# Kernel optimization log

Measured on AMD Instinct MI355X. Metric: run time of the kernel, lower is better.

The kernel has to match this reference:

```python
import jax, jax.numpy as jnp
from jax import lax
import numpy as np

D_MODEL = 2048
BATCH = 4
SEQ = 4096
DEPTH = 4
DEC_BATCH = 8
DEC_SEQ = 16

CHUNK = 64
MA_HEADS = 8
MA_HEAD_DIM = 256
MA_WIDTH = MA_HEADS * MA_HEAD_DIM
CONV_W = 4
HB_HEADS = 16
HB_KEY_DIM = 128
HB_VAL_DIM = 128
HB_WIDTH = HB_HEADS * HB_KEY_DIM
HB_VWIDTH = HB_HEADS * HB_VAL_DIM
D_FF = 4 * D_MODEL
N_IN = 4 * MA_WIDTH + 2 * HB_WIDTH + 2 * HB_VWIDTH + 2 * D_MODEL + 2 * MA_HEADS
EPS = 1e-6
NEG = -1e30


def rmsnorm(x, g):
    xf = x.astype(jnp.float32)
    y = xf * lax.rsqrt(jnp.mean(xf * xf, axis=-1, keepdims=True) + EPS)
    return (y * g.astype(jnp.float32)).astype(x.dtype)


def head_rmsnorm(h, g):
    y = h * lax.rsqrt(jnp.mean(h * h, axis=-1, keepdims=True) + EPS)
    return y.reshape(h.shape[:2] + (-1,)) * g.astype(jnp.float32)


def to_chunks(a, L):
    B, T = a.shape[:2]
    return jnp.swapaxes(a.reshape((B, T // L, L) + a.shape[2:]), 0, 1)


def from_chunks(a):
    a = jnp.swapaxes(a, 0, 1)
    return a.reshape((a.shape[0], a.shape[1] * a.shape[2]) + a.shape[3:])


def causal_dwconv(buf, u, w, b):
    full = jnp.concatenate([buf.astype(jnp.float32), u], axis=1)
    T = u.shape[1]
    wf = w.astype(jnp.float32)
    y = b.astype(jnp.float32) + full[:, 0:T] * wf[0]
    for j in range(1, CONV_W):
        y = y + full[:, j:j + T] * wf[j]
    return y, full[:, -(CONV_W - 1):]


def mlstm_step(carry, inp):
    c_mat, n_vec, m_run = carry
    q, k, v, ig, lf = inp
    L = q.shape[1]
    mask = jnp.tril(jnp.ones((L, L), dtype=bool))
    b = jnp.swapaxes(jnp.cumsum(lf, axis=1), 1, 2)
    igt = jnp.swapaxes(ig, 1, 2)
    log_d = jnp.where(mask, b[..., :, None] - b[..., None, :] + igt[..., None, :], NEG)
    log_inter = b + m_run[..., None]
    m_t = jnp.maximum(log_inter, jnp.max(log_d, axis=-1))
    d = jnp.exp(log_d - m_t[..., None])
    w_inter = jnp.exp(log_inter - m_t)
    s = jnp.einsum('blhd,bshd->bhls', q, k) * d
    num = (jnp.einsum('bhls,bshv->blhv', s, v)
           + jnp.swapaxes(w_inter, 1, 2)[..., None] * jnp.einsum('blhd,bhdv->blhv', q, c_mat))
    qn = jnp.sum(s, axis=-1) + w_inter * jnp.einsum('blhd,bhd->bhl', q, n_vec)
    denom = jnp.maximum(jnp.abs(qn), jnp.exp(-m_t))
    h = num / jnp.swapaxes(denom, 1, 2)[..., None]
    w_last = jnp.swapaxes(d[..., -1, :], 1, 2)[..., None]
    decay = w_inter[..., -1]
    c_new = decay[..., None, None] * c_mat + jnp.einsum('bshd,bshv->bhdv', k * w_last, v)
    n_new = decay[..., None] * n_vec + jnp.sum(k * w_last, axis=1)
    return (c_new, n_new, m_t[..., -1]), h


def mlstm_scan(q, k, v, ig, lf, c0, n0, m0):
    L = min(CHUNK, q.shape[1])
    xs = (to_chunks(q, L), to_chunks(k, L), to_chunks(v, L), to_chunks(ig, L), to_chunks(lf, L))
    init = (c0.astype(jnp.float32), n0.astype(jnp.float32), m0.astype(jnp.float32))
    (c1, n1, m1), h = lax.scan(mlstm_step, init, xs)
    return from_chunks(h), c1, n1, m1


def hgrn_step(s_mat, inp):
    q, k, v, lf = inp
    L = q.shape[1]
    mask = jnp.tril(jnp.ones((L, L), dtype=bool))[:, :, None, None]
    b = jnp.cumsum(lf, axis=1)
    decay = jnp.exp(jnp.where(mask, b[:, :, None] - b[:, None, :], NEG))
    a = jnp.einsum('btshd,bshd->bhts', decay * q[:, :, None], k)
    o = jnp.einsum('bhts,bshv->bthv', a, v) + jnp.einsum('bthd,bhdv->bthv', q * jnp.exp(b), s_mat)
    b_last = b[:, -1]
    s_new = (jnp.exp(b_last)[..., None] * s_mat
             + jnp.einsum('bshd,bshv->bhdv', k * jnp.exp(b_last[:, None] - b), v))
    return s_new, o


def hgrn_scan(q, k, v, lf, s0):
    L = min(CHUNK, q.shape[1])
    xs = (to_chunks(q, L), to_chunks(k, L), to_chunks(v, L), to_chunks(lf, L))
    s1, o = lax.scan(hgrn_step, s0.astype(jnp.float32), xs)
    return from_chunks(o), s1


def mixer_block(h, conv_buf, c0, n0, m0, s0, lb, w_in, b_in, conv_w, conv_b,
                ma_norm, hb_norm, w_br_a, w_br_b, w_o):
    B, T, _ = h.shape
    dt = h.dtype
    z = (h @ w_in + b_in).astype(jnp.float32)
    cuts = [int(i) for i in np.cumsum([2 * MA_WIDTH, MA_WIDTH, MA_WIDTH, HB_WIDTH, HB_WIDTH,
                                      HB_VWIDTH, HB_VWIDTH, D_MODEL, D_MODEL, MA_HEADS])]
    qk_a, v_a, o_a, q_b, f_b, i_b, og_b, g_a, g_b, ig_a, fg_a = jnp.split(z, cuts, axis=-1)
    qk_a, new_buf = causal_dwconv(conv_buf, qk_a, conv_w, conv_b)
    q_a, k_a = jnp.split(jax.nn.silu(qk_a), 2, axis=-1)
    q_a = q_a.reshape(B, T, MA_HEADS, MA_HEAD_DIM)
    k_a = k_a.reshape(B, T, MA_HEADS, MA_HEAD_DIM) * (MA_HEAD_DIM ** -0.5)
    v_a = v_a.reshape(B, T, MA_HEADS, MA_HEAD_DIM)
    h_a, c1, n1, m1 = mlstm_scan(q_a, k_a, v_a, ig_a, jax.nn.log_sigmoid(fg_a), c0, n0, m0)
    y_a = head_rmsnorm(h_a, ma_norm) * jax.nn.sigmoid(o_a)
    lb = lb.astype(jnp.float32)
    f_gate = lb + (1.0 - lb) * jax.nn.sigmoid(f_b)
    log_f = jnp.log(f_gate)
    k_b = (1.0 - lb) * jax.nn.sigmoid(-f_b)
    q_b = jax.nn.silu(q_b)
    hshape = (B, T, HB_HEADS, HB_KEY_DIM)
    h_b, s1 = hgrn_scan(q_b.reshape(hshape), k_b.reshape(hshape),
                        i_b.reshape(B, T, HB_HEADS, HB_VAL_DIM), log_f.reshape(hshape), s0)
    y_b = head_rmsnorm(h_b, hb_norm) * jax.nn.sigmoid(og_b)
    merged = (jax.nn.sigmoid(g_a) * (y_a.astype(dt) @ w_br_a)
              + jax.nn.sigmoid(g_b) * (y_b.astype(dt) @ w_br_b))
    out = merged.astype(dt) @ w_o
    return out, new_buf, c1, n1, m1, s1


def trunk(x, c, conv_c, st_c, st_n, st_m, st_s, lb_all, ada_w, ada_b, norm1_g, norm2_g,
          w_in, b_in, conv_w, conv_b, ma_norm, hb_norm, w_br_a, w_br_b, w_o, w_up, w_down, final_g):
    cs = jax.nn.silu(c)
    bufs, cms, nvs, mrs, sms = [], [], [], [], []
    for l in range(DEPTH):
        mod = (cs @ ada_w[l] + ada_b[l])[:, None, :]
        sh1, sc1, g1, sh2, sc2, g2 = jnp.split(mod, 6, axis=-1)
        h = rmsnorm(x, norm1_g[l]) * (1 + sc1) + sh1
        out, buf, c1, n1, m1, s1 = mixer_block(h, conv_c[l], st_c[l], st_n[l], st_m[l], st_s[l], lb_all[l],
                                               w_in[l], b_in[l], conv_w[l], conv_b[l], ma_norm[l], hb_norm[l],
                                               w_br_a[l], w_br_b[l], w_o[l])
        x = x + (g1 * out).astype(x.dtype)
        h = rmsnorm(x, norm2_g[l]) * (1 + sc2) + sh2
        u = jnp.square(jax.nn.relu(h @ w_up[l]))
        x = x + (g2 * (u @ w_down[l])).astype(x.dtype)
        bufs.append(buf); cms.append(c1); nvs.append(n1); mrs.append(m1); sms.append(s1)
    y = rmsnorm(x, final_g)
    return y, jnp.stack(bufs), jnp.stack(cms), jnp.stack(nvs), jnp.stack(mrs), jnp.stack(sms)


def setup_inputs(seed: int = 0) -> dict:
    key = jax.random.key(seed)
    ks = jax.random.split(key, 32)
    f32 = jnp.float32

    def nrm(k, shape, s):
        return jax.random.normal(k, shape, f32) * s

    D = D_MODEL
    b_in = nrm(ks[13], (DEPTH, N_IN), 0.02)
    fg_off = jax.random.uniform(ks[14], (DEPTH, MA_HEADS), f32, minval=3.0, maxval=6.0)
    b_in = b_in.at[:, N_IN - MA_HEADS:].add(fg_off)
    return {
        'x_prompt': nrm(ks[0], (BATCH, SEQ, D), 1.0),
        'x_sample': nrm(ks[1], (DEC_BATCH, DEC_SEQ, D), 1.0),
        'cache_conv': nrm(ks[2], (DEPTH, DEC_BATCH, CONV_W - 1, 2 * MA_WIDTH), 1.0),
        'state_mlstm_C': nrm(ks[3], (DEPTH, DEC_BATCH, MA_HEADS, MA_HEAD_DIM, MA_HEAD_DIM), 0.1),
        'state_mlstm_n': nrm(ks[4], (DEPTH, DEC_BATCH, MA_HEADS, MA_HEAD_DIM), 0.1),
        'state_mlstm_m': nrm(ks[5], (DEPTH, DEC_BATCH, MA_HEADS), 1.0),
        'state_hgrn': nrm(ks[6], (DEPTH, DEC_BATCH, HB_HEADS, HB_KEY_DIM, HB_VAL_DIM), 0.3),
        'c_prompt': nrm(ks[7], (BATCH, D), 1.0),
        'c_sample': nrm(ks[8], (DEC_BATCH, D), 1.0),
        'ada_w': nrm(ks[9], (DEPTH, D, 6 * D), 0.5 * D ** -0.5),
        'ada_b': nrm(ks[10], (DEPTH, 6 * D), 0.02),
        'norm1_g': 1.0 + nrm(ks[11], (DEPTH, D), 0.02),
        'norm2_g': 1.0 + nrm(ks[12], (DEPTH, D), 0.02),
        'w_in': nrm(ks[15], (DEPTH, D, N_IN), D ** -0.5),
        'b_in': b_in,
        'conv_w': nrm(ks[16], (DEPTH, CONV_W, 2 * MA_WIDTH), 0.5),
        'conv_b': nrm(ks[17], (DEPTH, 2 * MA_WIDTH), 0.02),
        'ma_norm': 1.0 + nrm(ks[18], (DEPTH, MA_WIDTH), 0.02),
        'hgrn_lb_raw': nrm(ks[19], (DEPTH, HB_WIDTH), 1.0),
        'hb_norm': 1.0 + nrm(ks[20], (DEPTH, HB_VWIDTH), 0.02),
        'w_br_a': nrm(ks[21], (DEPTH, MA_WIDTH, D), MA_WIDTH ** -0.5),
        'w_br_b': nrm(ks[22], (DEPTH, HB_VWIDTH, D), HB_VWIDTH ** -0.5),
        'w_o': nrm(ks[23], (DEPTH, D, D), D ** -0.5),
        'w_up': nrm(ks[24], (DEPTH, D, D_FF), D ** -0.5),
        'w_down': nrm(ks[25], (DEPTH, D_FF, D), D_FF ** -0.5),
        'final_g': 1.0 + nrm(ks[26], (D,), 0.02),
    }


def reference(x_prompt, x_sample, cache_conv, state_mlstm_C, state_mlstm_n, state_mlstm_m, state_hgrn,
              c_prompt, c_sample, ada_w, ada_b, norm1_g, norm2_g, w_in, b_in, conv_w, conv_b, ma_norm,
              hgrn_lb_raw, hb_norm, w_br_a, w_br_b, w_o, w_up, w_down, final_g):
    lb_sm = jax.nn.softmax(hgrn_lb_raw.astype(jnp.float32), axis=0)
    lb_all = jnp.cumsum(lb_sm, axis=0) - lb_sm[0]
    weights = (ada_w, ada_b, norm1_g, norm2_g, w_in, b_in, conv_w, conv_b, ma_norm, hb_norm,
               w_br_a, w_br_b, w_o, w_up, w_down, final_g)
    bp = x_prompt.shape[0]
    f32 = jnp.float32
    z_conv = jnp.zeros((DEPTH, bp, CONV_W - 1, 2 * MA_WIDTH), f32)
    z_c = jnp.zeros((DEPTH, bp, MA_HEADS, MA_HEAD_DIM, MA_HEAD_DIM), f32)
    z_n = jnp.zeros((DEPTH, bp, MA_HEADS, MA_HEAD_DIM), f32)
    z_m = jnp.zeros((DEPTH, bp, MA_HEADS), f32)
    z_s = jnp.zeros((DEPTH, bp, HB_HEADS, HB_KEY_DIM, HB_VAL_DIM), f32)
    y_prompt, conv_p, c_p, n_p, m_p, s_p = trunk(x_prompt, c_prompt, z_conv, z_c, z_n, z_m, z_s,
                                                 lb_all, *weights)
    y_sample, conv_s, c_s, n_s, m_s, s_s = trunk(x_sample, c_sample, cache_conv, state_mlstm_C,
                                                 state_mlstm_n, state_mlstm_m, state_hgrn,
                                                 lb_all, *weights)
    return (y_prompt, y_sample, conv_p, c_p, n_p, m_p, s_p, conv_s, c_s, n_s, m_s, s_s)
```

## Files before the change

### kernel.hip

```cpp
#include <hip/hip_runtime.h>
#include <cstdio>
#include <cstdint>
#ifndef MK_PER_PHASE
#define MK_PER_PHASE 0
#endif
namespace pg8 {
#define PG8_LAS __attribute__((address_space(3)))
typedef unsigned short bf16_t;
typedef short bf16x8 __attribute__((ext_vector_type(8)));
typedef float f32x4 __attribute__((ext_vector_type(4)));
typedef unsigned u32x4 __attribute__((ext_vector_type(4)));
constexpr int BM = 256, BK = 64, HALF = 128, HTB = HALF * BK * 2  , STAGE_BYTES = 8 * HTB, NXCD = 8, WGM = 8;

__host__ __device__ __forceinline__ int lds_byte(int r, int c) { const int st = (r >> 4) * 2 + (c >> 5), rr = r & 15, cc = c & 31, ob = rr * 64 + cc * 2; return st * 1024 + (ob ^ (((ob >> 9) & 1) << 5)); }
__host__ __device__ __forceinline__ void stage_rc(int b, int& R, int& C) { const int st = b / 1024, sb = b % 1024, swz = sb ^ (((sb >> 9) & 1) << 5); R = (st >> 1) * 16 + swz / 64; C = (st & 1) * 32 + (swz % 64) / 2; }
__host__ __device__ __forceinline__ int perm32(int rho) { const int n = rho >> 4, i = rho & 15; return 8 * (i >> 2) + 4 * n + (i & 3); }

struct Unit { int pm, pn, k0, nt, half; };
struct Gemm { const bf16_t* A; const bf16_t* Bt; int M, N, K; };

struct StaticOrder {
    int nM, nN, nwg, G, c;
    __host__ __device__ void init(int M, int N, int G_, int c_) { nM = M / BM; nN = N / BM; nwg = nM * nN; G = G_; c = c_; }
    __host__ __device__ __forceinline__ bool next(int i, Unit& u) const {
        const long L = (long)i * G + c; if (L >= nwg) return false;
        int wgid = (int)L; { const int q = nwg / NXCD, r = nwg % NXCD, xcd = wgid % NXCD, off = wgid / NXCD; wgid = (xcd < r ? xcd * (q + 1) : r * (q + 1) + (xcd - r) * q) + off; }
        const int nig = WGM * nN, gid = wgid / nig, fm = gid * WGM, gsz = (nM - fm) < WGM ? (nM - fm) : WGM;
        u.pm = fm + ((wgid % nig) % gsz); u.pn = (wgid % nig) / gsz; return true;
    }
    __device__ __forceinline__ void a_ready(const Unit&) const {}
    __device__ __forceinline__ void done(const Unit&) const {}
};

struct SplitOrder {
    int nM, nN, nwg, G, c, S, ntK, wgm;
    __device__ __forceinline__ void init(int Mfull, int N, int K, int S_, int G_, int c_, int wgm_ = 4) { nM = Mfull / BM; nN = N / BM; nwg = nM * nN; G = G_; c = c_; S = S_; ntK = K / BK; wgm = wgm_; }
    __device__ __forceinline__ bool next(int i, Unit& u) const {
        const long L = (long)i * G + c; const bool full = L < nwg; const int j = full ? 0 : (int)(L - nwg);
        if (!full && j >= nN * S) return false;
        int wgid = full ? (int)L : 0; { const int q = nwg / NXCD, r = nwg % NXCD, xcd = wgid % NXCD, off = wgid / NXCD; wgid = (xcd < r ? xcd * (q + 1) : r * (q + 1) + (xcd - r) * q) + off; }
        const int nig = wgm * nN, gid = wgid / nig, fm = gid * wgm, gsz = (nM - fm) < wgm ? (nM - fm) : wgm;
        const int pm_f = fm + ((wgid % nig) % gsz), pn_f = (wgid % nig) / gsz;
        const int nts = ntK / S;
        const int pm = full ? pm_f : nM, pn = full ? pn_f : (j % nN), k0 = full ? 0 : (j / nN) * nts, nt = full ? ntK : nts, half = full ? 0 : 1;
        u = Unit{pm, pn, k0, nt, half}; return true;
    }
    __device__ __forceinline__ void a_ready(const Unit&) const {}
    __device__ __forceinline__ void done(const Unit&) const {}
};

__device__ __forceinline__ unsigned cvt_pk_bf16(float lo, float hi) { unsigned r; asm volatile("v_cvt_pk_bf16_f32 %0, %1, %2" : "=v"(r) : "v"(lo), "v"(hi)); return r; }
typedef float f32x2 __attribute__((ext_vector_type(2)));
template <class Epi, class Sched, bool ALIGN_EPI = false, bool SP2 = false>
__device__ __forceinline__ void gemm_phase(PG8_LAS unsigned char* lds, const Gemm g, const Sched& S, const Epi& E) {
    int tid_ = threadIdx.x; asm volatile("" : "+v"(tid_));
    const int tid = tid_, wid = __builtin_amdgcn_readfirstlane(tid >> 6), lane = tid & 63, wr = wid >> 2, wc = wid & 3, fr = lane & 15, fq = lane >> 4;
    const int K = g.K;
    unsigned voffA[2], voffB[2];
#pragma unroll
    for (int i = 0; i < 2; ++i) { int R, C; stage_rc(tid * 16 + i * 8192, R, C); const int Rb = Epi::PERM ? ((R & ~31) + perm32(R & 31)) : R;
        voffA[i] = (unsigned)(R * K + C) * 2u; voffB[i] = (unsigned)(Rb * K + C) * 2u; }
    const size_t kstep = (size_t)(BK * 2);
    const size_t hstep = (size_t)HALF * K * 2;
    const size_t tstep = 2 * hstep;
    const unsigned ldsw = (unsigned)wid * 1024u;
    const int aoff = lds_byte(wr * 64 + fr, fq * 8), boff = lds_byte(wc * 32 + fr, fq * 8);
#define PG8_SA(b, h) (((b) * 2 + (h)) * HTB)
#define PG8_SB(b, h) ((4 + (b) * 2 + (h)) * HTB)
// ... 17 lines not shown
#pragma unroll
            for (int m = 0; m < 4; ++m)
#pragma unroll
                for (int n = 0; n < 2; ++n) acc[a][b][m][n] = (f32x4){0.f, 0.f, 0.f, 0.f};
    bf16x8 At[4][2], B0[2][2], B1[2][2];
    const char* cA = (const char*)g.A + (size_t)cur.pm * tstep + (size_t)cur.k0 * kstep; const char* cB = (const char*)g.Bt + (size_t)cur.pn * tstep + (size_t)cur.k0 * kstep;
    S.a_ready(cur);
    if constexpr (SP2) {
        PG8_STAGE(PG8_SB(0, 0), cB, voffB); PG8_STAGE(PG8_SB(0, 1), cB + hstep, voffB); PG8_STAGE(PG8_SA(0, 0), cA, voffA); PG8_STAGE(PG8_SA(0, 1), cA + hstep, voffA);
        if (wr == 1) PG8_BAR;
        PG8_WAIT_V(2); PG8_BAR;
        PG8_STAGE(PG8_SB(1, 0), cB + kstep, voffB); PG8_STAGE(PG8_SA(1, 0), cA + kstep, voffA); PG8_STAGE(PG8_SB(1, 1), cB + hstep + kstep, voffB);
        PG8_WAIT_V(6); PG8_BAR;
    } else {
        PG8_STAGE(PG8_SB(0, 0), cB, voffB); PG8_STAGE(PG8_SA(0, 0), cA, voffA); PG8_STAGE(PG8_SB(0, 1), cB + hstep, voffB); PG8_STAGE(PG8_SA(0, 1), cA + hstep, voffA);
        if (wr == 1) PG8_BAR;
        PG8_WAIT_V(4); PG8_BAR;
        PG8_STAGE(PG8_SB(1, 0), cB + kstep, voffB); PG8_STAGE(PG8_SA(1, 0), cA + kstep, voffA); PG8_STAGE(PG8_SB(1, 1), cB + hstep + kstep, voffB);
        PG8_WAIT_V(6); PG8_BAR;
    }
    for (;;) {
        const bool has_next = S.next(ui + 1, nxt);
        const char* nA = has_next ? (const char*)g.A + (size_t)nxt.pm * tstep + (size_t)nxt.k0 * kstep : cA; const char* nB = has_next ? (const char*)g.Bt + (size_t)nxt.pn * tstep + (size_t)nxt.k0 * kstep : cB;
        const int nt = cur.nt; const bool fullrows = (cur.half == 0);
#ifdef PROBE_KTWICE
        _Pragma("nounroll") for (int pass_ = 0; pass_ < 2; ++pass_) { const char* nA_ = pass_ == 0 ? cA : nA; const char* nB_ = pass_ == 0 ? cB : nB;
#else
        { const char* nA_ = nA; const char* nB_ = nB;
#endif
        for (int t = 0; t < nt; t += 2) {
            const bool last = (t == nt - 2);
            const char* a1 = cA + (size_t)(t + 1) * kstep;
            const char* a2 = last ? nA_ : cA + (size_t)(t + 2) * kstep; const char* b2 = last ? nB_ : cB + (size_t)(t + 2) * kstep;
            const char* a3 = a2 + kstep; const char* b3 = b2 + kstep;
            if (last && has_next) S.a_ready(nxt);
            if constexpr (SP2) {
            PG8_LDB(B0, 0, 0); PG8_LDB(B1, 0, 1); PG8_SCHED; PG8_LDA(At, 0, 0); PG8_STAGE(PG8_SA(1, 1), a1 + hstep, voffA);
            PG8_WAIT_V(8); PG8_WAIT_L(0); PG8_BAR; PG8_MMA(0, 0, At, B0); PG8_MMA(0, 1, At, B1); PG8_BAR; PG8_SCHED;
            PG8_LDA(At, 0, 1); PG8_STAGE(PG8_SB(0, 0), b2, voffB); PG8_STAGE(PG8_SB(0, 1), b2 + hstep, voffB); PG8_STAGE(PG8_SA(0, 0), a2, voffA);
            PG8_WAIT_V(8); PG8_WAIT_L(0); PG8_BAR; if (fullrows) { PG8_MMA(1, 0, At, B0); PG8_MMA(1, 1, At, B1); } PG8_BAR; PG8_SCHED;
            PG8_LDB(B0, 1, 0); PG8_LDB(B1, 1, 1); PG8_SCHED; PG8_LDA(At, 1, 0); PG8_STAGE(PG8_SA(0, 1), a2 + hstep, voffA);
            PG8_WAIT_V(8); PG8_WAIT_L(0); PG8_BAR; PG8_MMA(0, 0, At, B0); PG8_MMA(0, 1, At, B1); PG8_BAR; PG8_SCHED;
            PG8_LDA(At, 1, 1); PG8_STAGE(PG8_SB(1, 0), b3, voffB); PG8_STAGE(PG8_SB(1, 1), b3 + hstep, voffB); PG8_STAGE(PG8_SA(1, 0), a3, voffA);
            PG8_WAIT_V(8); PG8_WAIT_L(0); PG8_BAR; if (fullrows) { PG8_MMA(1, 0, At, B0); PG8_MMA(1, 1, At, B1); } PG8_BAR; PG8_SCHED;
            } else {
            PG8_LDB(B0, 0, 0); PG8_SCHED; PG8_LDA(At, 0, 0); PG8_STAGE(PG8_SA(1, 1), a1 + hstep, voffA);
            PG8_WAIT_L(8); PG8_BAR; PG8_WAIT_L(0); PG8_MMA(0, 0, At, B0); PG8_BAR; PG8_SCHED;
            PG8_LDB(B1, 0, 1); PG8_STAGE(PG8_SB(0, 0), b2, voffB);
            PG8_BAR; PG8_WAIT_L(0); PG8_MMA(0, 1, At, B1); PG8_BAR;
            PG8_LDA(At, 0, 1); PG8_STAGE(PG8_SA(0, 0), a2, voffA);
            PG8_BAR; PG8_WAIT_L(0); if (fullrows) PG8_MMA(1, 0, At, B0); PG8_BAR; PG8_SCHED;
            PG8_STAGE(PG8_SB(0, 1), b2 + hstep, voffB);
            PG8_WAIT_V(6); PG8_BAR; if (fullrows) PG8_MMA(1, 1, At, B1); PG8_BAR;
            PG8_LDB(B0, 1, 0); PG8_SCHED; PG8_LDA(At, 1, 0); PG8_STAGE(PG8_SA(0, 1), a2 + hstep, voffA);
            PG8_WAIT_L(8); PG8_BAR; PG8_WAIT_L(0); PG8_MMA(0, 0, At, B0); PG8_BAR; PG8_SCHED;
            PG8_LDB(B1, 1, 1); PG8_STAGE(PG8_SB(1, 0), b3, voffB);
            PG8_BAR; PG8_WAIT_L(0); PG8_MMA(0, 1, At, B1); PG8_BAR;
            PG8_LDA(At, 1, 1); PG8_STAGE(PG8_SA(1, 0), a3, voffA);
            PG8_BAR; PG8_WAIT_L(0); if (fullrows) PG8_MMA(1, 0, At, B0); PG8_BAR; PG8_SCHED;
            PG8_STAGE(PG8_SB(1, 1), b3 + hstep, voffB);
            PG8_WAIT_V(6); PG8_BAR; if (fullrows) PG8_MMA(1, 1, At, B1); PG8_BAR;
            }
        }
        }
#ifdef PROBE_KTWICE
        _Pragma("unroll") for (int a_ = 0; a_ < 2; ++a_) _Pragma("unroll") for (int b_ = 0; b_ < 2; ++b_) _Pragma("unroll") for (int m_ = 0; m_ < 4; ++m_) _Pragma("unroll") for (int n_ = 0; n_ < 2; ++n_) acc[a_][b_][m_][n_] = acc[a_][b_][m_][n_] * 0.5f;
#endif
        if constexpr (ALIGN_EPI) { if (wr == 0) PG8_BAR; }
        if constexpr (!Epi::AFTER_DRAIN) { E(acc, cur, wr, wc, fr, fq);
#ifdef PROBE_EPI_TWICE
            if constexpr (Epi::IDEMPOTENT) { asm volatile("" ::: "memory"); E(acc, cur, wr, wc, fr, fq); }
#endif
            S.done(cur); }
        if (!has_next) break;
#pragma unroll
        for (int a = 0; a < 2; ++a)
#pragma unroll
            for (int b = 0; b < 2; ++b)
#pragma unroll
                for (int m = 0; m < 4; ++m)
#pragma unroll
                    for (int n = 0; n < 2; ++n) acc[a][b][m][n] = (f32x4){0.f, 0.f, 0.f, 0.f};
        cur = nxt; cA = nA; cB = nB; ++ui;
        if constexpr (ALIGN_EPI) { if (wr == 1) PG8_BAR; }
// ... 39 lines not shown
struct EpiZ {
    static constexpr bool PERM = true, AFTER_DRAIN = false, IDEMPOTENT = true;
    bf16_t* Z; const float* bias; float* G;
    __device__ __forceinline__ void operator()(const f32x4 (&acc)[2][2][4][2], const Unit& u, int wr, int wc, int fr, int fq) const {
        const int row0 = u.pm * BM + wr * 64 + fr, col0 = u.pn * BM + wc * 32 + 8 * fq;
        const bool gates = (u.pn == 80) && (wc == 0) && (fq < 2);
        const f32x4 bb[2][2] = {{*(const f32x4*)(bias + col0), *(const f32x4*)(bias + col0 + 4)}, {*(const f32x4*)(bias + col0 + HALF), *(const f32x4*)(bias + col0 + HALF + 4)}};
#pragma unroll
        for (int bj = 0; bj < 2; ++bj) {
            const f32x4 b0 = bb[bj][0], b1 = bb[bj][1];
#pragma unroll
            for (int ai = 0; ai < 2; ++ai)
#pragma unroll
                for (int m = 0; m < 4; ++m) { const int row = row0 + ai * HALF + m * 16; bf16_t* rowp = Z + (size_t)row * NINP + col0;
                    const f32x4 v0 = acc[ai][bj][m][0] + b0, v1 = acc[ai][bj][m][1] + b1;
                    u32x4 w; w.x = cvt_pk_bf16(v0[0], v0[1]); w.y = cvt_pk_bf16(v0[2], v0[3]); w.z = cvt_pk_bf16(v1[0], v1[1]); w.w = cvt_pk_bf16(v1[2], v1[3]);
                    *(u32x4*)(rowp + bj * HALF) = w;
                    if (bj == 0 && gates) { float* gp = G + (size_t)row * 16 + 8 * fq; *(f32x4*)gp = v0; *(f32x4*)(gp + 4) = v1; } }
        }
    }
};
struct EpiGateTmp {
    static constexpr bool PERM = true, AFTER_DRAIN = false, IDEMPOTENT = false;
    const bf16_t* Zg; float* T;
    __device__ __forceinline__ void operator()(const f32x4 (&acc)[2][2][4][2], const Unit& u, int wr, int wc, int fr, int fq) const {
        const int row0 = u.pm * BM + wr * 64 + fr, col0 = u.pn * BM + wc * 32 + 8 * fq;
#pragma unroll
        for (int ai = 0; ai < 2; ++ai) {
            u32x4 gz[4][2];
#pragma unroll
            for (int m = 0; m < 4; ++m)
#pragma unroll
                for (int bj = 0; bj < 2; ++bj) gz[m][bj] = *(const u32x4*)(Zg + (size_t)(row0 + ai * HALF + m * 16) * NINP + col0 + bj * HALF);
#pragma unroll
            for (int m = 0; m < 4; ++m) { const int row = row0 + ai * HALF + m * 16;
#pragma unroll
                for (int bj = 0; bj < 2; ++bj) { const int c = col0 + bj * HALF; float gf[8]; unpack8(gz[m][bj], gf);
                    f32x4 v0 = acc[ai][bj][m][0], v1 = acc[ai][bj][m][1];
#pragma unroll
                    for (int j = 0; j < 4; ++j) { v0[j] *= sigm(gf[j]); v1[j] *= sigm(gf[4 + j]); }
                    float* tp = T + (size_t)row * D + c; *(f32x4*)tp = v0; *(f32x4*)(tp + 4) = v1; } }
            asm volatile("" ::: "memory");
        }
    }
};
struct EpiMerge {
    static constexpr bool PERM = true, AFTER_DRAIN = false, IDEMPOTENT = false;
    const bf16_t* Zg; const float* T; bf16_t* O;
    __device__ __forceinline__ void operator()(const f32x4 (&acc)[2][2][4][2], const Unit& u, int wr, int wc, int fr, int fq) const {
        const int row0 = u.pm * BM + wr * 64 + fr, col0 = u.pn * BM + wc * 32 + 8 * fq;
#pragma unroll
        for (int ai = 0; ai < 2; ++ai)
#pragma unroll
            for (int mp = 0; mp < 2; ++mp) {
                u32x4 gz[2][2]; f32x4 t0[2][2], t1[2][2];
#pragma unroll
                for (int mm = 0; mm < 2; ++mm)
#pragma unroll
                    for (int bj = 0; bj < 2; ++bj) { const int row = row0 + ai * HALF + (2 * mp + mm) * 16, c = col0 + bj * HALF; gz[mm][bj] = *(const u32x4*)(Zg + (size_t)row * NINP + c);
                        const float* tp = T + (size_t)row * D + c; t0[mm][bj] = *(const f32x4*)tp; t1[mm][bj] = *(const f32x4*)(tp + 4); }
#pragma unroll
                for (int mm = 0; mm < 2; ++mm)
#pragma unroll
                    for (int bj = 0; bj < 2; ++bj) { const int m = 2 * mp + mm, row = row0 + ai * HALF + m * 16, c = col0 + bj * HALF; float gf[8]; unpack8(gz[mm][bj], gf);
                        f32x4 v0 = t0[mm][bj], v1 = t1[mm][bj];
#pragma unroll
                        for (int j = 0; j < 4; ++j) { v0[j] += acc[ai][bj][m][0][j] * sigm(gf[j]); v1[j] += acc[ai][bj][m][1][j] * sigm(gf[4 + j]); }
                        u32x4 w; w.x = cvt_pk_bf16(v0[0], v0[1]); w.y = cvt_pk_bf16(v0[2], v0[3]); w.z = cvt_pk_bf16(v1[0], v1[1]); w.w = cvt_pk_bf16(v1[2], v1[3]);
                        *(u32x4*)(O + (size_t)row * D + c) = w; }
                asm volatile("" ::: "memory");
            }
    }
};
struct EpiResid {
    static constexpr bool PERM = false, AFTER_DRAIN = false, IDEMPOTENT = false;
    float* X; const float* gate; const float* Xsrc;
    __device__ __forceinline__ void operator()(const f32x4 (&acc)[2][2][4][2], const Unit& u, int wr, int wc, int fr, int fq) const {
        const int row0 = u.pm * BM + wr * 64 + fr, col0 = u.pn * BM + wc * 32 + 4 * fq;
        if (!u.half) {
            const float* gp = gate + (size_t)row_batch(u.pm * BM) * MODW + col0;
            const f32x4 gv[2][2] = {{*(const f32x4*)gp, *(const f32x4*)(gp + 16)}, {*(const f32x4*)(gp + HALF), *(const f32x4*)(gp + HALF + 16)}};
#pragma unroll
            for (int ai = 0; ai < 2; ++ai) {
                f32x4 xv[4][2][2];
#pragma unroll
                for (int m = 0; m < 4; ++m)
#pragma unroll
                    for (int bj = 0; bj < 2; ++bj)
#pragma unroll
                        for (int n = 0; n < 2; ++n) xv[m][bj][n] = *(const f32x4*)(Xsrc + (size_t)(row0 + ai * HALF + m * 16) * D + col0 + bj * HALF + n * 16);
// ... 388 lines not shown
#pragma unroll
            for (int j = 0; j < CR + 3; ++j) cur[j] = nxt[j];
        }
#undef CV_LOAD
    }
    {
        const int d = F.tid & 255, hf = F.tid >> 8;
        LAS unsigned char* FBs = F.lds; LAS unsigned char* QBs = F.lds + 32768; LAS float* xch = (LAS float*)(F.lds + 65536);
        u32x4 pf[4], pq[4];
#define HG_LOAD(hi_) do { const int ci_ = (hi_) >> 3, cb_ = ((hi_) & 7) * 256; const bool sm_ = ci_ >= NB * 64; const int r0_ = sm_ ? MPR + (ci_ - NB * 64) * 16 : ci_ * 64, Tv_ = sm_ ? 16 : 64; \
        _Pragma("unroll") for (int i = 0; i < 4; ++i) { const int idx = F.tid + 512 * i, rr = idx >> 5, sg = idx & 31; \
            if (rr < Tv_) { pf[i] = *(const GAS u32x4*)(Z + (size_t)(r0_ + rr) * NINP + ZFB + cb_ + 8 * sg); pq[i] = *(const GAS u32x4*)(Z + (size_t)(r0_ + rr) * NINP + ZQB + cb_ + 8 * sg); } } } while (0)
        int hi = (me + 56) % nb;
        if (hi < NHG) HG_LOAD(hi);
        for (; hi < NHG; hi += nb) {
            const int ci = hi >> 3, cbase = (hi & 7) * 256;
            const bool sample = ci >= NB * 64; const int r0 = sample ? MPR + (ci - NB * 64) * 16 : ci * 64; const int Tv = sample ? 16 : 64;
#pragma unroll
            for (int i = 0; i < 4; ++i) { const int idx = F.tid + 512 * i, rr = idx >> 5, sg = idx & 31;
                if (rr < Tv) { *(LAS u32x4*)(FBs + rr * 512 + sg * 16) = pf[i]; *(LAS u32x4*)(QBs + rr * 512 + sg * 16) = pq[i]; } }
            LBAR();
            if (hi + nb < NHG) HG_LOAD(hi + nb);
            const float lb = LB[cbase + d], oml = 1.0f - lb;
            float bc[32]; float run = 0.f;
#pragma unroll
            for (int i = 0; i < 32; ++i) { const int t = 32 * hf + i;
                if (t < Tv) { const float fb = fminf(fmaxf(bf2f(*(const LAS unsigned short*)(FBs + t * 512 + d * 2)), -30.f), 30.f); const float f = lb + oml * __builtin_amdgcn_rcpf(1.0f + __expf(-fb)); run += fmaxf(__logf(f), -60.0f); }
                bc[i] = run; }
            if (hf == 0) xch[d] = run;
            LBAR();
            const float base = hf ? xch[d] : 0.f; const float bR = hf ? base : run;
            if (hf) { E1[(size_t)ci * 2048 + cbase + d] = __expf(bR); E2[(size_t)ci * 2048 + cbase + d] = __expf(run); }
#pragma unroll
            for (int i = 0; i < 32; ++i) { const int t = 32 * hf + i;
                if (t < Tv) { const float fb = fminf(fmaxf(bf2f(*(const LAS unsigned short*)(FBs + t * 512 + d * 2)), -30.f), 30.f), qv = bf2f(*(const LAS unsigned short*)(QBs + t * 512 + d * 2));
                    const float e = __expf(-fb), s = __builtin_amdgcn_rcpf(1.0f + e), bt = base + bc[i];
                    const float q = qv * sigm(qv) * __expf(bt - bR), k = oml * e * s * __expf(bR - bt);
                    *(LAS unsigned short*)(QBs + t * 512 + d * 2) = (unsigned short)(cvtpk(q, q) & 0xffffu); *(LAS unsigned short*)(FBs + t * 512 + d * 2) = (unsigned short)(cvtpk(k, k) & 0xffffu); } }
            LBAR();
#pragma unroll
            for (int i = 0; i < 4; ++i) { const int idx = F.tid + 512 * i, rr = idx >> 5, sg = idx & 31;
                if (rr < Tv) { *(GAS u32x4*)(QB + (size_t)(r0 + rr) * D + cbase + 8 * sg) = *(const LAS u32x4*)(QBs + rr * 512 + sg * 16);
                               *(GAS u32x4*)(KB + (size_t)(r0 + rr) * D + cbase + 8 * sg) = *(const LAS u32x4*)(FBs + rr * 512 + sg * 16); } }
            LBAR();
        }
#undef HG_LOAD
    }
}

DI void headnorm_phase(const Ctx& F, int l) {
    const int gw = F.bid * 8 + F.wave, NGW = F.G * 8;
    const bf16* Z = (const bf16*)(F.ws + WS_Z); const bf16* HA = (const bf16*)(F.ws + WS_HA); const bf16* HB = (const bf16*)(F.ws + WS_HB);
    bf16* YA = (bf16*)(F.ws + WS_QA); bf16* YB = (bf16*)(F.ws + WS_KA);
    const float* ga = F.in[17] + (size_t)l * 2048; const float* gb = F.in[19] + (size_t)l * 2048;
    u32x4 ha[4], hb[4], oa[4], ob[4], na[4], nb[4], noa[4], nob[4];
#define HN_LOAD(row_, A_, B_, OA_, OB_) do { _Pragma("unroll") for (int j = 0; j < 4; ++j) { const int c_ = 512 * j + 8 * F.lane; \
        A_[j] = *(const GAS u32x4*)(HA + (size_t)(row_) * D + c_); B_[j] = *(const GAS u32x4*)(HB + (size_t)(row_) * D + c_); \
        OA_[j] = *(const GAS u32x4*)(Z + (size_t)(row_) * NINP + ZOA + c_); OB_[j] = *(const GAS u32x4*)(Z + (size_t)(row_) * NINP + ZOGB + c_); } } while (0)
    int row = gw;
    if (row < M) HN_LOAD(row, ha, hb, oa, ob);
// ... 311 lines not shown
#define GRID_BAR() xcd_barrier(bar)
#endif
#define LAUNDER() do { unsigned char* w_ = args.ws; float* o_ = args.out; int b_ = blockIdx.x, g_ = gridDim.x; asm volatile("" : "+s"(w_), "+s"(o_), "+s"(b_), "+s"(g_)); F.ws = w_; F.out = o_; F.bid = b_; F.G = g_; } while (0)
    const int lo = args.ph_lo, hi = args.ph_hi;
#ifndef PH_MASK
#define PH_MASK 0xFFFFu
#endif
#define IN(k) (lo <= (k) && (k) < hi)
#define EN(j) ((PH_MASK >> (j)) & 1u)
#ifndef DUP_MASK
#define DUP_MASK 0x0u
#endif
#define DUP(j) ((int)((DUP_MASK >> (j)) & 1u))
#define BOTH(k) (IN(k) && IN((k) + 1))
    if (EN(10) && IN(0)) { for (int rep_ = 0; rep_ <= DUP(10); ++rep_) { LAUNDER(); p0_prologue(F); if (rep_ < DUP(10) || BOTH(0)) GRID_BAR(); } }
    for (int l = 0; l < DEPTH; ++l) {
        const int pb = 1 + NPH_LAYER * l;
        { int t_ = threadIdx.x; asm volatile("" : "+v"(t_)); F.tid = t_; F.lane = t_ & 63; F.wave = __builtin_amdgcn_readfirstlane(t_ >> 6); }
        { unsigned char* w_ = args.ws; float* o_ = args.out; asm volatile("" : "+s"(w_), "+s"(o_)); F.ws = w_; F.out = o_; }
        unsigned char* wl = F.ws + WS_W + (size_t)l * W_LAYER;
        const float* modl = (const float*)(F.ws + WS_MOD) + (size_t)l * 12 * MODW;
        if (EN(0) && IN(pb + 0)) { for (int rep_ = 0; rep_ <= DUP(0); ++rep_) { LAUNDER(); norm_phase(F, F.in[11] + (size_t)l * D, modl, 0, D, l == 0 ? F.in[0] : (const float*)(F.ws + WS_X)); if (rep_ < DUP(0) || BOTH(pb + 0)) GRID_BAR(); } }
        if (EN(1) && IN(pb + 1)) { for (int rep_ = 0; rep_ <= DUP(1); ++rep_) { LAUNDER();
            pg8::Gemm gm{(const pg8::bf16_t*)(F.ws + WS_H), (const pg8::bf16_t*)(wl + W_WIN), MP, NINP, D}; pg8::SplitOrder S; S.init(MPR, NINP, D, 1, F.G, F.bid);
            pg8::EpiZ E{(pg8::bf16_t*)(F.ws + WS_Z), (const float*)(F.ws + WS_BIN) + (size_t)l * NINP, (float*)(F.ws + WS_G)};
            pg8::gemm_phase<pg8::EpiZ, pg8::SplitOrder, true, true>(F.lds + RING_OFF, gm, S, E);
            if (rep_ < DUP(1) || BOTH(pb + 1)) GRID_BAR();
        } }
        if (EN(2) && IN(pb + 2)) { for (int rep_ = 0; rep_ <= DUP(2); ++rep_) { LAUNDER(); prep_phase(F, l); if (rep_ < DUP(2) || BOTH(pb + 2)) GRID_BAR(); } }
        if (EN(3) && IN(pb + 3)) { for (int rep_ = 0; rep_ <= DUP(3); ++rep_) { LAUNDER(); scan_phase(F, l); if (rep_ < DUP(3) || BOTH(pb + 3)) GRID_BAR(); } }
        if (EN(4) && IN(pb + 4)) { for (int rep_ = 0; rep_ <= DUP(4); ++rep_) { LAUNDER(); headnorm_phase(F, l); if (rep_ < DUP(4) || BOTH(pb + 4)) GRID_BAR(); } }
        if (EN(5) && IN(pb + 5)) { for (int rep_ = 0; rep_ <= DUP(5); ++rep_) { LAUNDER();
            { pg8::Gemm gm{(const pg8::bf16_t*)(F.ws + WS_KA), (const pg8::bf16_t*)(wl + W_WBB), MP, D, D}; pg8::SplitOrder S; S.init(MPR, D, D, 1, F.G, F.bid);
              pg8::EpiGateTmp E{(const pg8::bf16_t*)(F.ws + WS_Z) + ZGB, (float*)(F.ws + WS_HA)};
              pg8::gemm_phase<pg8::EpiGateTmp, pg8::SplitOrder, true, true>(F.lds + RING_OFF, gm, S, E); }
            VM_WAIT(); __syncthreads();
            { pg8::Gemm gm{(const pg8::bf16_t*)(F.ws + WS_QA), (const pg8::bf16_t*)(wl + W_WBA), MP, D, D}; pg8::SplitOrder S; S.init(MPR, D, D, 1, F.G, F.bid);
              pg8::EpiMerge E{(const pg8::bf16_t*)(F.ws + WS_Z) + ZGA, (const float*)(F.ws + WS_HA), (pg8::bf16_t*)(F.ws + WS_QB)};
              pg8::gemm_phase<pg8::EpiMerge, pg8::SplitOrder, true, true>(F.lds + RING_OFF, gm, S, E); }
            if (rep_ < DUP(5) || BOTH(pb + 5)) GRID_BAR();
        } }
        if (EN(6) && IN(pb + 6)) { for (int rep_ = 0; rep_ <= DUP(6); ++rep_) { LAUNDER();
            pg8::Gemm gm{(const pg8::bf16_t*)(F.ws + WS_QB), (const pg8::bf16_t*)(wl + W_WO), MP, D, D}; pg8::SplitOrder S; S.init(MPR, D, D, 4, F.G, F.bid);
            pg8::EpiResid E{(float*)(F.ws + (rep_ < DUP(6) ? WS_HB : WS_X)), modl + 2 * D, l == 0 ? F.in[0] : (const float*)(F.ws + WS_X)};
            pg8::gemm_phase<pg8::EpiResid, pg8::SplitOrder, true, true>(F.lds + RING_OFF, gm, S, E);
            if (rep_ < DUP(6) || BOTH(pb + 6)) GRID_BAR();
        } }
        if (EN(7) && IN(pb + 7)) { for (int rep_ = 0; rep_ <= DUP(7); ++rep_) { LAUNDER(); norm_phase(F, F.in[12] + (size_t)l * D, modl, 3 * D, 4 * D, (const float*)(F.ws + WS_X)); if (rep_ < DUP(7) || BOTH(pb + 7)) GRID_BAR(); } }
        if (EN(8) && IN(pb + 8)) { for (int rep_ = 0; rep_ <= DUP(8); ++rep_) { LAUNDER();
            pg8::Gemm gm{(const pg8::bf16_t*)(F.ws + WS_H), (const pg8::bf16_t*)(wl + W_WUP), MP, DFF, D}; pg8::SplitOrder S; S.init(MPR, DFF, D, 1, F.G, F.bid);
            pg8::EpiRelu2 E{(pg8::bf16_t*)(F.ws + WS_Z), DFF};
            pg8::gemm_phase<pg8::EpiRelu2, pg8::SplitOrder, true, true>(F.lds + RING_OFF, gm, S, E);
            if (rep_ < DUP(8) || BOTH(pb + 8)) GRID_BAR();
        } }
        if (EN(9) && IN(pb + 9)) { for (int rep_ = 0; rep_ <= DUP(9); ++rep_) { LAUNDER();
            pg8::Gemm gm{(const pg8::bf16_t*)(F.ws + WS_Z), (const pg8::bf16_t*)(wl + W_WDN), MP, D, DFF}; pg8::SplitOrder S; S.init(MPR, D, DFF, 16, F.G, F.bid, 4);
            pg8::EpiResid E{(float*)(F.ws + (rep_ < DUP(9) ? WS_HB : WS_X)), modl + 5 * D, (const float*)(F.ws + WS_X)};
            pg8::gemm_phase<pg8::EpiResid, pg8::SplitOrder, true, true>(F.lds + RING_OFF, gm, S, E);
            if (rep_ < DUP(9) || BOTH(pb + 9)) GRID_BAR();
        } }
    }
// ... 32 lines not shown
```

Baseline: 13.95 ms.

## Store gated branch temp in bf16, reuse forget sigmoid in HGRN prep, add narrow tile flag

The branch-B gated projection temporary now goes to a bf16 buffer (WS_HB) instead of f32 WS_HA, which halves the temp traffic between the two merge GEMMs. The cost is one extra rounding step before the merge. The HGRN2 prep stage keeps the forget sigmoid from its first pass and computes k as oml*(1-s)/exp(bt-bR) with a clamped exponent, which drops the recomputation and one exp. The GEMM's fullrows skip of the lower-half MMAs on split-K tail units is removed. A new 'narrow' unit flag is computed for the last N tile of the input projection but is not used yet.

```diff
diff --git a/kernel.hip b/kernel.hip
--- a/kernel.hip
+++ b/kernel.hip
@@ -16,7 +16,7 @@
 __host__ __device__ __forceinline__ void stage_rc(int b, int& R, int& C) { const int st = b / 1024, sb = b % 1024, swz = sb ^ (((sb >> 9) & 1) << 5); R = (st >> 1) * 16 + swz / 64; C = (st & 1) * 32 + (swz % 64) / 2; }
 __host__ __device__ __forceinline__ int perm32(int rho) { const int n = rho >> 4, i = rho & 15; return 8 * (i >> 2) + 4 * n + (i & 3); }
 
-struct Unit { int pm, pn, k0, nt, half; };
+struct Unit { int pm, pn, k0, nt, half, narrow; };
 struct Gemm { const bf16_t* A; const bf16_t* Bt; int M, N, K; };
 
 struct StaticOrder {
@@ -33,8 +33,8 @@
 };
 
 struct SplitOrder {
-    int nM, nN, nwg, G, c, S, ntK, wgm;
-    __device__ __forceinline__ void init(int Mfull, int N, int K, int S_, int G_, int c_, int wgm_ = 4) { nM = Mfull / BM; nN = N / BM; nwg = nM * nN; G = G_; c = c_; S = S_; ntK = K / BK; wgm = wgm_; }
+    int nM, nN, nwg, G, c, S, ntK, wgm, npn;
+    __device__ __forceinline__ void init(int Mfull, int N, int K, int S_, int G_, int c_, int wgm_ = 4) { nM = Mfull / BM; nN = N / BM; nwg = nM * nN; G = G_; c = c_; S = S_; ntK = K / BK; wgm = wgm_; npn = -1; }
     __device__ __forceinline__ bool next(int i, Unit& u) const {
         const long L = (long)i * G + c; const bool full = L < nwg; const int j = full ? 0 : (int)(L - nwg);
         if (!full && j >= nN * S) return false;
@@ -43,7 +43,7 @@
         const int pm_f = fm + ((wgid % nig) % gsz), pn_f = (wgid % nig) / gsz;
         const int nts = ntK / S;
         const int pm = full ? pm_f : nM, pn = full ? pn_f : (j % nN), k0 = full ? 0 : (j / nN) * nts, nt = full ? ntK : nts, half = full ? 0 : 1;
-        u = Unit{pm, pn, k0, nt, half}; return true;
+        u = Unit{pm, pn, k0, nt, half, pn == npn ? 1 : 0}; return true;
     }
     __device__ __forceinline__ void a_ready(const Unit&) const {}
     __device__ __forceinline__ void done(const Unit&) const {}
@@ -107,7 +107,7 @@
     for (;;) {
         const bool has_next = S.next(ui + 1, nxt);
         const char* nA = has_next ? (const char*)g.A + (size_t)nxt.pm * tstep + (size_t)nxt.k0 * kstep : cA; const char* nB = has_next ? (const char*)g.Bt + (size_t)nxt.pn * tstep + (size_t)nxt.k0 * kstep : cB;
-        const int nt = cur.nt; const bool fullrows = (cur.half == 0);
+        const int nt = cur.nt;
 #ifdef PROBE_KTWICE
         _Pragma("nounroll") for (int pass_ = 0; pass_ < 2; ++pass_) { const char* nA_ = pass_ == 0 ? cA : nA; const char* nB_ = pass_ == 0 ? cB : nB;
 #else
@@ -123,28 +123,28 @@
             PG8_LDB(B0, 0, 0); PG8_LDB(B1, 0, 1); PG8_SCHED; PG8_LDA(At, 0, 0); PG8_STAGE(PG8_SA(1, 1), a1 + hstep, voffA);
             PG8_WAIT_V(8); PG8_WAIT_L(0); PG8_BAR; PG8_MMA(0, 0, At, B0); PG8_MMA(0, 1, At, B1); PG8_BAR; PG8_SCHED;
             PG8_LDA(At, 0, 1); PG8_STAGE(PG8_SB(0, 0), b2, voffB); PG8_STAGE(PG8_SB(0, 1), b2 + hstep, voffB); PG8_STAGE(PG8_SA(0, 0), a2, voffA);
-            PG8_WAIT_V(8); PG8_WAIT_L(0); PG8_BAR; if (fullrows) { PG8_MMA(1, 0, At, B0); PG8_MMA(1, 1, At, B1); } PG8_BAR; PG8_SCHED;
+            PG8_WAIT_V(8); PG8_WAIT_L(0); PG8_BAR; PG8_MMA(1, 0, At, B0); PG8_MMA(1, 1, At, B1); PG8_BAR; PG8_SCHED;
             PG8_LDB(B0, 1, 0); PG8_LDB(B1, 1, 1); PG8_SCHED; PG8_LDA(At, 1, 0); PG8_STAGE(PG8_SA(0, 1), a2 + hstep, voffA);
             PG8_WAIT_V(8); PG8_WAIT_L(0); PG8_BAR; PG8_MMA(0, 0, At, B0); PG8_MMA(0, 1, At, B1); PG8_BAR; PG8_SCHED;
             PG8_LDA(At, 1, 1); PG8_STAGE(PG8_SB(1, 0), b3, voffB); PG8_STAGE(PG8_SB(1, 1), b3 + hstep, voffB); PG8_STAGE(PG8_SA(1, 0), a3, voffA);
-            PG8_WAIT_V(8); PG8_WAIT_L(0); PG8_BAR; if (fullrows) { PG8_MMA(1, 0, At, B0); PG8_MMA(1, 1, At, B1); } PG8_BAR; PG8_SCHED;
+            PG8_WAIT_V(8); PG8_WAIT_L(0); PG8_BAR; PG8_MMA(1, 0, At, B0); PG8_MMA(1, 1, At, B1); PG8_BAR; PG8_SCHED;
             } else {
             PG8_LDB(B0, 0, 0); PG8_SCHED; PG8_LDA(At, 0, 0); PG8_STAGE(PG8_SA(1, 1), a1 + hstep, voffA);
             PG8_WAIT_L(8); PG8_BAR; PG8_WAIT_L(0); PG8_MMA(0, 0, At, B0); PG8_BAR; PG8_SCHED;
             PG8_LDB(B1, 0, 1); PG8_STAGE(PG8_SB(0, 0), b2, voffB);
             PG8_BAR; PG8_WAIT_L(0); PG8_MMA(0, 1, At, B1); PG8_BAR;
             PG8_LDA(At, 0, 1); PG8_STAGE(PG8_SA(0, 0), a2, voffA);
-            PG8_BAR; PG8_WAIT_L(0); if (fullrows) PG8_MMA(1, 0, At, B0); PG8_BAR; PG8_SCHED;
+            PG8_BAR; PG8_WAIT_L(0); PG8_MMA(1, 0, At, B0); PG8_BAR; PG8_SCHED;
             PG8_STAGE(PG8_SB(0, 1), b2 + hstep, voffB);
-            PG8_WAIT_V(6); PG8_BAR; if (fullrows) PG8_MMA(1, 1, At, B1); PG8_BAR;
+            PG8_WAIT_V(6); PG8_BAR; PG8_MMA(1, 1, At, B1); PG8_BAR;
             PG8_LDB(B0, 1, 0); PG8_SCHED; PG8_LDA(At, 1, 0); PG8_STAGE(PG8_SA(0, 1), a2 + hstep, voffA);
             PG8_WAIT_L(8); PG8_BAR; PG8_WAIT_L(0); PG8_MMA(0, 0, At, B0); PG8_BAR; PG8_SCHED;
             PG8_LDB(B1, 1, 1); PG8_STAGE(PG8_SB(1, 0), b3, voffB);
             PG8_BAR; PG8_WAIT_L(0); PG8_MMA(0, 1, At, B1); PG8_BAR;
             PG8_LDA(At, 1, 1); PG8_STAGE(PG8_SA(1, 0), a3, voffA);
-            PG8_BAR; PG8_WAIT_L(0); if (fullrows) PG8_MMA(1, 0, At, B0); PG8_BAR; PG8_SCHED;
+            PG8_BAR; PG8_WAIT_L(0); PG8_MMA(1, 0, At, B0); PG8_BAR; PG8_SCHED;
             PG8_STAGE(PG8_SB(1, 1), b3 + hstep, voffB);
-            PG8_WAIT_V(6); PG8_BAR; if (fullrows) PG8_MMA(1, 1, At, B1); PG8_BAR;
+            PG8_WAIT_V(6); PG8_BAR; PG8_MMA(1, 1, At, B1); PG8_BAR;
             }
         }
         }
@@ -230,7 +230,7 @@
 };
 struct EpiGateTmp {
     static constexpr bool PERM = true, AFTER_DRAIN = false, IDEMPOTENT = false;
-    const bf16_t* Zg; float* T;
+    const bf16_t* Zg; bf16_t* T;
     __device__ __forceinline__ void operator()(const f32x4 (&acc)[2][2][4][2], const Unit& u, int wr, int wc, int fr, int fq) const {
         const int row0 = u.pm * BM + wr * 64 + fr, col0 = u.pn * BM + wc * 32 + 8 * fq;
 #pragma unroll
@@ -247,33 +247,34 @@
                     f32x4 v0 = acc[ai][bj][m][0], v1 = acc[ai][bj][m][1];
 #pragma unroll
                     for (int j = 0; j < 4; ++j) { v0[j] *= sigm(gf[j]); v1[j] *= sigm(gf[4 + j]); }
-                    float* tp = T + (size_t)row * D + c; *(f32x4*)tp = v0; *(f32x4*)(tp + 4) = v1; } }
+                    u32x4 w; w.x = cvt_pk_bf16(v0[0], v0[1]); w.y = cvt_pk_bf16(v0[2], v0[3]); w.z = cvt_pk_bf16(v1[0], v1[1]); w.w = cvt_pk_bf16(v1[2], v1[3]);
+                    *(u32x4*)(T + (size_t)row * D + c) = w; } }
             asm volatile("" ::: "memory");
         }
     }
 };
 struct EpiMerge {
     static constexpr bool PERM = true, AFTER_DRAIN = false, IDEMPOTENT = false;
-    const bf16_t* Zg; const float* T; bf16_t* O;
+    const bf16_t* Zg; const bf16_t* T; bf16_t* O;
     __device__ __forceinline__ void operator()(const f32x4 (&acc)[2][2][4][2], const Unit& u, int wr, int wc, int fr, int fq) const {
         const int row0 = u.pm * BM + wr * 64 + fr, col0 = u.pn * BM + wc * 32 + 8 * fq;
 #pragma unroll
         for (int ai = 0; ai < 2; ++ai)
 #pragma unroll
             for (int mp = 0; mp < 2; ++mp) {
-                u32x4 gz[2][2]; f32x4 t0[2][2], t1[2][2];
+                u32x4 gz[2][2], tz[2][2];
 #pragma unroll
                 for (int mm = 0; mm < 2; ++mm)
 #pragma unroll
                     for (int bj = 0; bj < 2; ++bj) { const int row = row0 + ai * HALF + (2 * mp + mm) * 16, c = col0 + bj * HALF; gz[mm][bj] = *(const u32x4*)(Zg + (size_t)row * NINP + c);
-                        const float* tp = T + (size_t)row * D + c; t0[mm][bj] = *(const f32x4*)tp; t1[mm][bj] = *(const f32x4*)(tp + 4); }
+                        tz[mm][bj] = *(const u32x4*)(T + (size_t)row * D + c); }
 #pragma unroll
                 for (int mm = 0; mm < 2; ++mm)
 #pragma unroll
                     for (int bj = 0; bj < 2; ++bj) { const int m = 2 * mp + mm, row = row0 + ai * HALF + m * 16, c = col0 + bj * HALF; float gf[8]; unpack8(gz[mm][bj], gf);
-                        f32x4 v0 = t0[mm][bj], v1 = t1[mm][bj];
-#pragma unroll
-                        for (int j = 0; j < 4; ++j) { v0[j] += acc[ai][bj][m][0][j] * sigm(gf[j]); v1[j] += acc[ai][bj][m][1][j] * sigm(gf[4 + j]); }
+                        float tf[8]; unpack8(tz[mm][bj], tf); f32x4 v0, v1;
+#pragma unroll
+                        for (int j = 0; j < 4; ++j) { v0[j] = tf[j] + acc[ai][bj][m][0][j] * sigm(gf[j]); v1[j] = tf[4 + j] + acc[ai][bj][m][1][j] * sigm(gf[4 + j]); }
                         u32x4 w; w.x = cvt_pk_bf16(v0[0], v0[1]); w.y = cvt_pk_bf16(v0[2], v0[3]); w.z = cvt_pk_bf16(v1[0], v1[1]); w.w = cvt_pk_bf16(v1[2], v1[3]);
                         *(u32x4*)(O + (size_t)row * D + c) = w; }
                 asm volatile("" ::: "memory");
@@ -708,10 +709,10 @@
             LBAR();
             if (hi + nb < NHG) HG_LOAD(hi + nb);
             const float lb = LB[cbase + d], oml = 1.0f - lb;
-            float bc[32]; float run = 0.f;
-#pragma unroll
-            for (int i = 0; i < 32; ++i) { const int t = 32 * hf + i;
-                if (t < Tv) { const float fb = fminf(fmaxf(bf2f(*(const LAS unsigned short*)(FBs + t * 512 + d * 2)), -30.f), 30.f); const float f = lb + oml * __builtin_amdgcn_rcpf(1.0f + __expf(-fb)); run += fmaxf(__logf(f), -60.0f); }
+            float bc[32], sg[32]; float run = 0.f;
+#pragma unroll
+            for (int i = 0; i < 32; ++i) { const int t = 32 * hf + i; sg[i] = 0.f;
+                if (t < Tv) { const float fb = fminf(fmaxf(bf2f(*(const LAS unsigned short*)(FBs + t * 512 + d * 2)), -30.f), 30.f); sg[i] = __builtin_amdgcn_rcpf(1.0f + __expf(-fb)); const float f = lb + oml * sg[i]; run += fmaxf(__logf(f), -60.0f); }
                 bc[i] = run; }
             if (hf == 0) xch[d] = run;
             LBAR();
@@ -719,9 +720,9 @@
             if (hf) { E1[(size_t)ci * 2048 + cbase + d] = __expf(bR); E2[(size_t)ci * 2048 + cbase + d] = __expf(run); }
 #pragma unroll
             for (int i = 0; i < 32; ++i) { const int t = 32 * hf + i;
-                if (t < Tv) { const float fb = fminf(fmaxf(bf2f(*(const LAS unsigned short*)(FBs + t * 512 + d * 2)), -30.f), 30.f), qv = bf2f(*(const LAS unsigned short*)(QBs + t * 512 + d * 2));
-                    const float e = __expf(-fb), s = __builtin_amdgcn_rcpf(1.0f + e), bt = base + bc[i];
-                    const float q = qv * sigm(qv) * __expf(bt - bR), k = oml * e * s * __expf(bR - bt);
+                if (t < Tv) { const float qv = bf2f(*(const LAS unsigned short*)(QBs + t * 512 + d * 2)), bt = base + bc[i];
+                    const float ed = __expf(fminf(fmaxf(bt - bR, -80.f), 80.f));
+                    const float q = qv * sigm(qv) * ed, k = oml * (1.0f - sg[i]) * __builtin_amdgcn_rcpf(ed);
                     *(LAS unsigned short*)(QBs + t * 512 + d * 2) = (unsigned short)(cvtpk(q, q) & 0xffffu); *(LAS unsigned short*)(FBs + t * 512 + d * 2) = (unsigned short)(cvtpk(k, k) & 0xffffu); } }
             LBAR();
 #pragma unroll
@@ -1079,7 +1080,7 @@
         const float* modl = (const float*)(F.ws + WS_MOD) + (size_t)l * 12 * MODW;
         if (EN(0) && IN(pb + 0)) { for (int rep_ = 0; rep_ <= DUP(0); ++rep_) { LAUNDER(); norm_phase(F, F.in[11] + (size_t)l * D, modl, 0, D, l == 0 ? F.in[0] : (const float*)(F.ws + WS_X)); if (rep_ < DUP(0) || BOTH(pb + 0)) GRID_BAR(); } }
         if (EN(1) && IN(pb + 1)) { for (int rep_ = 0; rep_ <= DUP(1); ++rep_) { LAUNDER();
-            pg8::Gemm gm{(const pg8::bf16_t*)(F.ws + WS_H), (const pg8::bf16_t*)(wl + W_WIN), MP, NINP, D}; pg8::SplitOrder S; S.init(MPR, NINP, D, 1, F.G, F.bid);
+            pg8::Gemm gm{(const pg8::bf16_t*)(F.ws + WS_H), (const pg8::bf16_t*)(wl + W_WIN), MP, NINP, D}; pg8::SplitOrder S; S.init(MPR, NINP, D, 1, F.G, F.bid); S.npn = NINP / 256 - 1;
             pg8::EpiZ E{(pg8::bf16_t*)(F.ws + WS_Z), (const float*)(F.ws + WS_BIN) + (size_t)l * NINP, (float*)(F.ws + WS_G)};
             pg8::gemm_phase<pg8::EpiZ, pg8::SplitOrder, true, true>(F.lds + RING_OFF, gm, S, E);
             if (rep_ < DUP(1) || BOTH(pb + 1)) GRID_BAR();
@@ -1089,11 +1090,11 @@
         if (EN(4) && IN(pb + 4)) { for (int rep_ = 0; rep_ <= DUP(4); ++rep_) { LAUNDER(); headnorm_phase(F, l); if (rep_ < DUP(4) || BOTH(pb + 4)) GRID_BAR(); } }
         if (EN(5) && IN(pb + 5)) { for (int rep_ = 0; rep_ <= DUP(5); ++rep_) { LAUNDER();
             { pg8::Gemm gm{(const pg8::bf16_t*)(F.ws + WS_KA), (const pg8::bf16_t*)(wl + W_WBB), MP, D, D}; pg8::SplitOrder S; S.init(MPR, D, D, 1, F.G, F.bid);
-              pg8::EpiGateTmp E{(const pg8::bf16_t*)(F.ws + WS_Z) + ZGB, (float*)(F.ws + WS_HA)};
+              pg8::EpiGateTmp E{(const pg8::bf16_t*)(F.ws + WS_Z) + ZGB, (pg8::bf16_t*)(F.ws + WS_HB)};
               pg8::gemm_phase<pg8::EpiGateTmp, pg8::SplitOrder, true, true>(F.lds + RING_OFF, gm, S, E); }
             VM_WAIT(); __syncthreads();
             { pg8::Gemm gm{(const pg8::bf16_t*)(F.ws + WS_QA), (const pg8::bf16_t*)(wl + W_WBA), MP, D, D}; pg8::SplitOrder S; S.init(MPR, D, D, 1, F.G, F.bid);
-              pg8::EpiMerge E{(const pg8::bf16_t*)(F.ws + WS_Z) + ZGA, (const float*)(F.ws + WS_HA), (pg8::bf16_t*)(F.ws + WS_QB)};
+              pg8::EpiMerge E{(const pg8::bf16_t*)(F.ws + WS_Z) + ZGA, (const pg8::bf16_t*)(F.ws + WS_HB), (pg8::bf16_t*)(F.ws + WS_QB)};
               pg8::gemm_phase<pg8::EpiMerge, pg8::SplitOrder, true, true>(F.lds + RING_OFF, gm, S, E); }
             if (rep_ < DUP(5) || BOTH(pb + 5)) GRID_BAR();
         } }
```

New measurement: 13.76 ms. No clear change (-1.4%).
